# Kernel tuning notes

Hardware: AMD Instinct MI355X
Metric: run time of the kernel (lower is better)

Reference implementation:

```python
"""Hybrid decoder block: parallel gated merge (Griffin-style) of a causal multi-scale pooling mixer (PoolFormer-style) and an HGRN2 gated linear recurrence with state expansion, followed by a dense SwiGLU FFN.

Inputs:  x (BATCH, SEQ, D_MODEL) float32 plus per-layer parameters (leading DEPTH axis).
Output:  (BATCH, SEQ, D_MODEL), final RMSNorm applied.
"""
import jax, jax.numpy as jnp
from jax import lax

D_MODEL = 4096
BATCH = 1
SEQ = 8192
DEPTH = 1

EPS = 1e-6
POOL_WIDTH = D_MODEL // 2
POOL_WINDOWS = (2, 4, 8, 16)
N_POOL_GROUPS = len(POOL_WINDOWS)
POOL_GROUP = POOL_WIDTH // N_POOL_GROUPS
HGRN_WIDTH = D_MODEL // 2
HGRN_HEAD_DIM = 128
HGRN_HEADS = HGRN_WIDTH // HGRN_HEAD_DIM
CHUNK = 64
D_FF = -(-8 * D_MODEL // (3 * 256)) * 256
N_IN = POOL_WIDTH + 4 * HGRN_WIDTH + 2 * D_MODEL
SPLITS = (POOL_WIDTH,
          POOL_WIDTH + HGRN_WIDTH,
          POOL_WIDTH + 2 * HGRN_WIDTH,
          POOL_WIDTH + 3 * HGRN_WIDTH,
          POOL_WIDTH + 4 * HGRN_WIDTH,
          POOL_WIDTH + 4 * HGRN_WIDTH + D_MODEL)


def rms_norm(x, w):
    xf = x.astype(jnp.float32)
    y = xf * lax.rsqrt(jnp.mean(xf * xf, axis=-1, keepdims=True) + EPS)
    return (y * w.astype(jnp.float32)).astype(x.dtype)


def causal_multiscale_pool(z):
    """z: (B,T,POOL_WIDTH) -> (B,T,N_POOL_GROUPS,POOL_GROUP) float32.
    Group g: mean over trailing window POOL_WINDOWS[g] (positions max(0,t-w+1)..t, pad excluded) minus z_t."""
    B, T, _ = z.shape
    zf = z.astype(jnp.float32).reshape(B, T, N_POOL_GROUPS, POOL_GROUP)
    cs = jnp.concatenate([jnp.zeros((B, 1, N_POOL_GROUPS, POOL_GROUP), jnp.float32),
                          jnp.cumsum(zf, axis=1)], axis=1)
    t = jnp.arange(T)
    outs = []
    for gi, w in enumerate(POOL_WINDOWS):
        start = jnp.maximum(t + 1 - w, 0)
        window_sum = cs[:, 1:, gi] - cs[:, start, gi]
        count = (t + 1 - start).astype(jnp.float32)[None, :, None]
        outs.append(window_sum / count)
    pooled = jnp.stack(outs, axis=2)
    return pooled - zf


def hgrn2_chunkwise(q, k, v, log_f):
    """q,k,log_f: (B,T,H,DK); v: (B,T,H,DV), float32.
    S_t = diag(f_t) S_{t-1} + k_t v_t^T,  o_t = S_t^T q_t, with k_t = 1 - f_t. Returns (B,T,H,DV)."""
    B, T, H, DK = q.shape
    DV = v.shape[-1]
    n = T // CHUNK

    def to_chunks(a):
        return a.reshape(B, n, CHUNK, H, a.shape[-1]).transpose(1, 0, 3, 2, 4)

    qc, kc, vc, gc = to_chunks(q), to_chunks(k), to_chunks(v), to_chunks(log_f)
    causal = jnp.tril(jnp.ones((CHUNK, CHUNK), dtype=bool))[:, :, None]

    def step(S, inp):
        qb, kb, vb, gb = inp
        b = jnp.cumsum(gb, axis=2)
        diff = b[:, :, :, None, :] - b[:, :, None, :, :]
        decay = jnp.exp(jnp.where(causal, diff, -jnp.inf))
        scores = jnp.einsum('bhtk,bhtsk,bhsk->bhts', qb, decay, kb)
        o_intra = jnp.einsum('bhts,bhsv->bhtv', scores, vb)
        o_inter = jnp.einsum('bhtk,bhkv->bhtv', qb * jnp.exp(b), S)
        b_end = b[:, :, -1:, :]
        k_dec = kb * jnp.exp(b_end - b)
        S_new = jnp.exp(b_end[:, :, 0, :])[..., None] * S + jnp.einsum('bhsk,bhsv->bhkv', k_dec, vb)
        return S_new, o_intra + o_inter

    S0 = jnp.zeros((B, H, DK, DV), jnp.float32)
    _, ys = lax.scan(step, S0, (qc, kc, vc, gc))
    return ys.transpose(1, 0, 3, 2, 4).reshape(B, T, H, DV)


def setup_inputs(seed: int = 0) -> dict:
    key = jax.random.key(seed)
    ks = jax.random.split(key, 16)
    f32 = jnp.float32

    def dense(k, shape, fan_in):
        return jax.random.normal(k, shape, f32) * (fan_in ** -0.5)

    def gain(k, shape):
        return 1.0 + 0.02 * jax.random.normal(k, shape, f32)

    L = DEPTH
    return {
        "x": jax.random.normal(ks[0], (BATCH, SEQ, D_MODEL), f32),
        "g_mix": gain(ks[1], (L, D_MODEL)),
        "w_in": dense(ks[2], (L, D_MODEL, N_IN), D_MODEL),
        "w_pool_group": dense(ks[3], (L, N_POOL_GROUPS, POOL_GROUP, POOL_GROUP), POOL_GROUP),
        "pool_scale": gain(ks[4], (L, POOL_WIDTH)),
        "lb_param": 0.5 * jax.random.normal(ks[5], (L + 1, HGRN_WIDTH), f32),
        "hgrn_norm": gain(ks[6], (L, HGRN_WIDTH)),
        "w_up_pool": dense(ks[7], (L, POOL_WIDTH, D_MODEL), POOL_WIDTH),
        "w_up_hgrn": dense(ks[8], (L, HGRN_WIDTH, D_MODEL), HGRN_WIDTH),
        "w_out": dense(ks[9], (L, D_MODEL, D_MODEL), D_MODEL),
        "g_ffn": gain(ks[10], (L, D_MODEL)),
        "w_ffn_gate": dense(ks[11], (L, D_MODEL, D_FF), D_MODEL),
        "w_ffn_up": dense(ks[12], (L, D_MODEL, D_FF), D_MODEL),
        "w_ffn_down": dense(ks[13], (L, D_FF, D_MODEL), D_FF),
        "g_final": gain(ks[14], (D_MODEL,)),
    }


def reference(x, g_mix, w_in, w_pool_group, pool_scale, lb_param, hgrn_norm,
              w_up_pool, w_up_hgrn, w_out, g_ffn, w_ffn_gate, w_ffn_up, w_ffn_down, g_final):
    B, T, _ = x.shape
    f32 = jnp.float32
    lower_bounds = jnp.cumsum(jax.nn.softmax(lb_param.astype(f32), axis=0), axis=0)

    def heads(a):
        return a.reshape(B, T, HGRN_HEADS, HGRN_HEAD_DIM)

    h = x
    for l in range(DEPTH):
        u = rms_norm(h, g_mix[l])
        proj = u @ w_in[l]
        z_pool, q, f_logit, i_in, o_gate, gate_a, gate_b = jnp.split(proj, SPLITS, axis=-1)

        pooled = causal_multiscale_pool(z_pool).astype(x.dtype)
        y_pool = jnp.einsum('btng,nge->btne', pooled, w_pool_group[l])
        y_pool = (y_pool * pool_scale[l].reshape(N_POOL_GROUPS, POOL_GROUP)).reshape(B, T, POOL_WIDTH)

        lb = lower_bounds[l]
        f = lb + (1.0 - lb) * jax.nn.sigmoid(f_logit.astype(f32))
        k = 1.0 - f
        log_f = jnp.log(f)
        qh = jax.nn.silu(q.astype(f32))
        o = hgrn2_chunkwise(heads(qh), heads(k), heads(i_in.astype(f32)), heads(log_f))
        o = rms_norm(o, hgrn_norm[l].reshape(HGRN_HEADS, HGRN_HEAD_DIM))
        y_hgrn = (o.reshape(B, T, HGRN_WIDTH) * jax.nn.silu(o_gate.astype(f32))).astype(x.dtype)

        merged = (jax.nn.sigmoid(gate_a) * (y_pool @ w_up_pool[l])
                  + jax.nn.sigmoid(gate_b) * (y_hgrn @ w_up_hgrn[l]))
        h = h + merged @ w_out[l]

        v = rms_norm(h, g_ffn[l])
        h = h + (jax.nn.silu(v @ w_ffn_gate[l]) * (v @ w_ffn_up[l])) @ w_ffn_down[l]

    return rms_norm(h, g_final)
```

## Files before the change

kernel.hip:

```cpp
#include <hip/hip_runtime.h>
#include <cstdio>
#include <cstdint>

#ifndef PROBE_DUP
#define PROBE_DUP -1
#endif
#ifndef PROBE_REPS
#define PROBE_REPS 1
#endif
#ifndef MK_N_LAUNCHES
#define MK_N_LAUNCHES 1
#endif

namespace pg8 {
#define PG8_LAS __attribute__((address_space(3)))
typedef unsigned short bf16_t;
typedef short bf16x8 __attribute__((ext_vector_type(8)));
typedef float f32x4 __attribute__((ext_vector_type(4)));
typedef unsigned u32x4 __attribute__((ext_vector_type(4)));
typedef unsigned u32x2 __attribute__((ext_vector_type(2)));
constexpr int BM = 256, BK = 64, HALF = 128, HTB = HALF * BK * 2  , STAGE_BYTES = 8 * HTB, NXCD = 8, WGM = 8;

__host__ __device__ __forceinline__ int lds_byte(int r, int c) { const int st = (r >> 4) * 2 + (c >> 5), rr = r & 15, cc = c & 31, ob = rr * 64 + cc * 2; return st * 1024 + (ob ^ (((ob >> 9) & 1) << 5)); }
__host__ __device__ __forceinline__ void stage_rc(int b, int& R, int& C) { const int st = b / 1024, sb = b % 1024, swz = sb ^ (((sb >> 9) & 1) << 5); R = (st >> 1) * 16 + swz / 64; C = (st & 1) * 32 + (swz % 64) / 2; }
// ... 205 lines not shown
__device__ __forceinline__ unsigned xb_xcc_id() { return (unsigned)__builtin_amdgcn_s_getreg((3 << 11) | 20) & 0xFu; }
#define XB_SPIN(cond, bar) do { unsigned _sp = 0; while (cond) { __builtin_amdgcn_s_sleep(1); \
    if ((++_sp & 255u) == 0u) { if (xb_ld(&(bar)[XB_TMO])) break; if (_sp > XB_SPIN_CAP) { atomicAdd(&(bar)[XB_TMO], 1u); break; } } } } while (0)
struct XcdBarrier { unsigned* bar; unsigned x; volatile LAS unsigned* st; };
__device__ __forceinline__ XcdBarrier xcd_barrier_post(unsigned* bar, volatile LAS unsigned* st) {
    XcdBarrier b; b.bar = bar; b.x = xb_xcc_id(); b.st = st;
    if (threadIdx.x == 0) (void)xb_add(&bar[XB_XCNT(b.x)], 1u);
    return b;
}
__device__ __forceinline__ void xcd_barrier_complete(unsigned* bar, unsigned x, unsigned& nloc, unsigned& nx) {
    const unsigned G = gridDim.x * gridDim.y * gridDim.z;
    unsigned sum, cnt, mine, sp = 0u;
    for (;;) {
        sum = 0u; cnt = 0u; mine = 0u;
#pragma unroll
        for (unsigned j = 0; j < 16; ++j) { const unsigned c = xb_ld(&bar[XB_XCNT(j)]); sum += c; cnt += (c > 0u) ? 1u : 0u; mine = (j == x) ? c : mine; }
        if (sum == G) break;
        __builtin_amdgcn_s_sleep(1);
        if ((++sp & 255u) == 0u) { if (xb_ld(&bar[XB_TMO])) break; if (sp > XB_SPIN_CAP) { atomicAdd(&bar[XB_TMO], 1u); break; } }
    }
    nloc = mine > 0u ? mine : 1u; nx = cnt > 0u ? cnt : 1u;
}
__device__ __forceinline__ void xcd_barrier(const XcdBarrier& b) {
    asm volatile("s_waitcnt vmcnt(0)" ::: "memory");
    __syncthreads();
    if (threadIdx.x == 0) {
        unsigned* bar = b.bar;
        __builtin_amdgcn_s_waitcnt(0);
        unsigned nloc = b.st[0], nx = b.st[1];
        if (nloc == 0u) { xcd_barrier_complete(bar, b.x, nloc, nx); b.st[0] = nloc; b.st[1] = nx; }
        const unsigned old = xb_add(&bar[XB_XSUB(b.x)], 1u);
        const unsigned gen = old / nloc;
        if (old + 1u == (gen + 1u) * nloc) {
            __builtin_amdgcn_fence(__ATOMIC_RELEASE, "agent");
            asm volatile("s_waitcnt vmcnt(0)" ::: "memory");
            const unsigned og = xb_add(&bar[XB_TOP], 1u);
            const unsigned tg = og / nx;
            if (og + 1u == (tg + 1u) * nx) xb_add(&bar[XB_TOPGEN], 1u);
            else XB_SPIN(xb_ld(&bar[XB_TOPGEN]) == tg, bar);
            __builtin_amdgcn_fence(__ATOMIC_ACQUIRE, "agent");
            xb_add(&bar[XB_XGEN(b.x)], 1u);
            asm volatile("s_waitcnt vmcnt(0)" ::: "memory");
        } else {
            XB_SPIN(xb_ld(&bar[XB_XGEN(b.x)]) == gen, bar);
            __builtin_amdgcn_fence(__ATOMIC_ACQUIRE, "agent");
            asm volatile("s_waitcnt vmcnt(0)" ::: "memory");
        }
    }
    __syncthreads();
}

using pg8::Unit; using pg8::cvt_pk_bf16; using pg8::fsigmoid; using pg8::fsilu; using pg8::bf_lo; using pg8::bf_hi;
constexpr int BM = 256, HALF = 128;

struct EpiProj {
    static constexpr bool PERM = true;
    bf16* PROJ; const float* lbp;
    __device__ __forceinline__ void operator()(const f32x4 (&acc)[2][2][4][2], const Unit& u, int wr, int wc, int fr, int fq) const {
        const int row0 = u.pm * BM + wr * 64 + fr; const int cls = u.pn >> 3;
        int ldc, colt; size_t toff;
        if (cls < 5) { ldc = 2048; colt = (u.pn & 7) * 256; toff = (size_t)(cls + (cls >= 3 ? 1 : 0)) * ((size_t)T * 2048); }
        else { ldc = 4096; colt = (u.pn - (cls < 7 ? 40 : 56)) * 256; toff = (size_t)6 * ((size_t)T * 2048) + (cls < 7 ? (size_t)0 : (size_t)T * 4096); }
        bf16* base = PROJ + toff; bf16* G = PROJ + (size_t)2 * T * 2048; bf16* KK = PROJ + (size_t)3 * T * 2048;
        const int col0 = colt + wc * 32 + 8 * fq;
        if (cls == 2) {
            float lb[2][8];
#pragma unroll
            for (int bj = 0; bj < 2; ++bj) {
                const f32x4 p0a = *(const f32x4*)(lbp + col0 + bj * HALF), p0b = *(const f32x4*)(lbp + col0 + bj * HALF + 4);
                const f32x4 p1a = *(const f32x4*)(lbp + HW + col0 + bj * HALF), p1b = *(const f32x4*)(lbp + HW + col0 + bj * HALF + 4);
#pragma unroll
                for (int j = 0; j < 4; ++j) { lb[bj][j] = __builtin_amdgcn_rcpf(1.0f + __expf(p1a[j] - p0a[j])); lb[bj][4 + j] = __builtin_amdgcn_rcpf(1.0f + __expf(p1b[j] - p0b[j])); }
            }
#pragma unroll
            for (int ai = 0; ai < 2; ++ai)
#pragma unroll
                for (int m = 0; m < 4; ++m) { const size_t ro = (size_t)(row0 + ai * HALF + m * 16) * 2048 + col0;
#pragma unroll
                    for (int bj = 0; bj < 2; ++bj) { float gl[8], kv[8];
#pragma unroll
                        for (int n = 0; n < 2; ++n)
#pragma unroll
                            for (int j = 0; j < 4; ++j) { const float x = fminf(fmaxf(acc[ai][bj][m][n][j], -80.f), 80.f); const float e = __expf(-x); const float sg = __builtin_amdgcn_rcpf(1.0f + e); const float l = lb[bj][4 * n + j];
                                const float f = l + (1.0f - l) * sg; gl[4 * n + j] = __logf(f); kv[4 * n + j] = (1.0f - l) * (e * sg); }
                        pg8::u32x4 w; w.x = cvt_pk_bf16(gl[0], gl[1]); w.y = cvt_pk_bf16(gl[2], gl[3]); w.z = cvt_pk_bf16(gl[4], gl[5]); w.w = cvt_pk_bf16(gl[6], gl[7]);
                        *(pg8::u32x4*)(G + ro + bj * HALF) = w;
                        w.x = cvt_pk_bf16(kv[0], kv[1]); w.y = cvt_pk_bf16(kv[2], kv[3]); w.z = cvt_pk_bf16(kv[4], kv[5]); w.w = cvt_pk_bf16(kv[6], kv[7]);
                        *(pg8::u32x4*)(KK + ro + bj * HALF) = w; } }
            return;
        }
        const int act = (cls == 0 || cls == 3) ? 0 : (cls == 1 || cls == 4) ? 1 : 2;
#pragma unroll
        for (int ai = 0; ai < 2; ++ai)
#pragma unroll
            for (int m = 0; m < 4; ++m) { bf16* rowp = base + (size_t)(row0 + ai * HALF + m * 16) * ldc + col0;
#pragma unroll
                for (int bj = 0; bj < 2; ++bj) { f32x4 v0 = acc[ai][bj][m][0], v1 = acc[ai][bj][m][1];
                    if (act != 0) {
#pragma unroll
                        for (int j = 0; j < 4; ++j) { const float s0 = fsigmoid(v0[j]), s1 = fsigmoid(v1[j]); v0[j] = act == 1 ? v0[j] * s0 : s0; v1[j] = act == 1 ? v1[j] * s1 : s1; } }
                    pg8::u32x4 w; w.x = cvt_pk_bf16(v0[0], v0[1]); w.y = cvt_pk_bf16(v0[2], v0[3]); w.z = cvt_pk_bf16(v1[0], v1[1]); w.w = cvt_pk_bf16(v1[2], v1[3]);
                    *(pg8::u32x4*)(rowp + bj * HALF) = w; } }
    }
};
struct EpiScaleBf16 {
    static constexpr bool PERM = true;
    bf16* O; int ldc; const float* scale;
    __device__ __forceinline__ void operator()(const f32x4 (&acc)[2][2][4][2], const Unit& u, int wr, int wc, int fr, int fq) const {
        const int row0 = u.pm * BM + wr * 64 + fr, col0 = u.pn * BM + wc * 32 + 8 * fq;
        f32x4 sv[2][2];
#pragma unroll
        for (int bj = 0; bj < 2; ++bj)
#pragma unroll
            for (int n = 0; n < 2; ++n) sv[bj][n] = *(const f32x4*)(scale + col0 + bj * HALF + 4 * n);
#pragma unroll
        for (int ai = 0; ai < 2; ++ai)
#pragma unroll
            for (int m = 0; m < 4; ++m) { bf16* rowp = O + (size_t)(row0 + ai * HALF + m * 16) * ldc + col0;
#pragma unroll
                for (int bj = 0; bj < 2; ++bj) { const f32x4 v0 = acc[ai][bj][m][0] * sv[bj][0], v1 = acc[ai][bj][m][1] * sv[bj][1];
                    pg8::u32x4 w; w.x = cvt_pk_bf16(v0[0], v0[1]); w.y = cvt_pk_bf16(v0[2], v0[3]); w.z = cvt_pk_bf16(v1[0], v1[1]); w.w = cvt_pk_bf16(v1[2], v1[3]);
                    *(pg8::u32x4*)(rowp + bj * HALF) = w; } }
    }
};
struct EpiGateF32 {
    static constexpr bool PERM = true;
    float* X; const bf16* GT;
    __device__ __forceinline__ void operator()(const f32x4 (&acc)[2][2][4][2], const Unit& u, int wr, int wc, int fr, int fq) const {
        const int row0 = u.pm * BM + wr * 64 + fr, col0 = u.pn * BM + wc * 32 + 8 * fq;
#pragma unroll
        for (int ai = 0; ai < 2; ++ai)
#pragma unroll
            for (int m = 0; m < 4; ++m) { const size_t ro = (size_t)(row0 + ai * HALF + m * 16) * D + col0;
#pragma unroll
                for (int bj = 0; bj < 2; ++bj) { const pg8::u32x4 gw = *(const pg8::u32x4*)(GT + ro + bj * HALF);
                    f32x4 v0 = acc[ai][bj][m][0], v1 = acc[ai][bj][m][1];
                    v0[0] *= bf_lo(gw.x); v0[1] *= bf_hi(gw.x); v0[2] *= bf_lo(gw.y); v0[3] *= bf_hi(gw.y);
                    v1[0] *= bf_lo(gw.z); v1[1] *= bf_hi(gw.z); v1[2] *= bf_lo(gw.w); v1[3] *= bf_hi(gw.w);
                    *(f32x4*)(X + ro + bj * HALF) = v0; *(f32x4*)(X + ro + bj * HALF + 4) = v1; } }
    }
};
struct EpiGateAddBf16 {
    static constexpr bool PERM = true;
    const float* X; const bf16* GT; bf16* O;
    __device__ __forceinline__ void operator()(const f32x4 (&acc)[2][2][4][2], const Unit& u, int wr, int wc, int fr, int fq) const {
        const int row0 = u.pm * BM + wr * 64 + fr, col0 = u.pn * BM + wc * 32 + 8 * fq;
#pragma unroll
        for (int ai = 0; ai < 2; ++ai)
#pragma unroll
            for (int m = 0; m < 4; ++m) { const size_t ro = (size_t)(row0 + ai * HALF + m * 16) * D + col0;
#pragma unroll
                for (int bj = 0; bj < 2; ++bj) { const pg8::u32x4 gw = *(const pg8::u32x4*)(GT + ro + bj * HALF);
                    const f32x4 x0 = *(const f32x4*)(X + ro + bj * HALF), x1 = *(const f32x4*)(X + ro + bj * HALF + 4);
                    f32x4 v0 = acc[ai][bj][m][0], v1 = acc[ai][bj][m][1];
                    v0[0] = x0[0] + v0[0] * bf_lo(gw.x); v0[1] = x0[1] + v0[1] * bf_hi(gw.x); v0[2] = x0[2] + v0[2] * bf_lo(gw.y); v0[3] = x0[3] + v0[3] * bf_hi(gw.y);
                    v1[0] = x1[0] + v1[0] * bf_lo(gw.z); v1[1] = x1[1] + v1[1] * bf_hi(gw.z); v1[2] = x1[2] + v1[2] * bf_lo(gw.w); v1[3] = x1[3] + v1[3] * bf_hi(gw.w);
                    pg8::u32x4 w; w.x = cvt_pk_bf16(v0[0], v0[1]); w.y = cvt_pk_bf16(v0[2], v0[3]); w.z = cvt_pk_bf16(v1[0], v1[1]); w.w = cvt_pk_bf16(v1[2], v1[3]);
                    *(pg8::u32x4*)(O + ro + bj * HALF) = w; } }
    }
};
template <bool WITH_HB> struct EpiResid {
    static constexpr bool PERM = true;
    const float* R; float* H; bf16* HB; const float* gain; float* SSQ;
    __device__ __forceinline__ void operator()(const f32x4 (&acc)[2][2][4][2], const Unit& u, int wr, int wc, int fr, int fq) const {
        const int row0 = u.pm * BM + wr * 64 + fr, col0 = u.pn * BM + wc * 32 + 8 * fq;
        f32x4 gv[2][2];
        if (WITH_HB) {
// ... 40 lines not shown
        const int row0 = u.pm * BM + wr * 64 + fr, col0 = u.pn * HALF + wc * 32 + 8 * fq;
#pragma unroll
        for (int ai = 0; ai < 2; ++ai)
#pragma unroll
            for (int m = 0; m < 4; ++m) { const int row = row0 + ai * HALF + m * 16; const float r = RS[row - pm_lo * BM];
                float o[8];
#pragma unroll
                for (int n = 0; n < 2; ++n)
#pragma unroll
                    for (int j = 0; j < 4; ++j) { const float gt = acc[ai][0][m][n][j] * r, up = acc[ai][1][m][n][j] * r; o[4 * n + j] = fsilu(gt) * up; }
                pg8::u32x4 w; w.x = cvt_pk_bf16(o[0], o[1]); w.y = cvt_pk_bf16(o[2], o[3]); w.z = cvt_pk_bf16(o[4], o[5]); w.w = cvt_pk_bf16(o[6], o[7]);
                *(pg8::u32x4*)(O + (size_t)row * DFF + col0) = w; }
    }
};

struct Frame {
    LAS unsigned char* lds;
    volatile LAS unsigned* MISC;
    gu32* ctl;
    int tid, lane, wave;
    int vcu, G;
};
__device__ __forceinline__ float wave_sum(float v) {
#pragma unroll
    for (int o = 1; o < 64; o <<= 1) v += __shfl_xor(v, o);
    return v;
}
__device__ __forceinline__ void p0_transpose_item(const float* W, int N, bf16* WT, int ldt, int rowmode, LAS float* scr, int kb, int nb, int lane) {
    const int k0 = 64 * kb, n0 = 32 * nb;
    const int lk = lane >> 3, ln = (lane & 7) * 4;
#pragma unroll
    for (int i = 0; i < 8; ++i) { const int kk = 8 * i + lk; const f32x4 v = *(const GAS f32x4*)(W + (size_t)(k0 + kk) * N + n0 + ln);
        scr[kk * 33 + ln] = v[0]; scr[kk * 33 + ln + 1] = v[1]; scr[kk * 33 + ln + 2] = v[2]; scr[kk * 33 + ln + 3] = v[3]; }
    LDS_WAIT(); asm volatile("" ::: "memory");
    const int c = lane & 7;
#pragma unroll
    for (int j = 0; j < 4; ++j) { const int n = (lane >> 3) + 8 * j; const LAS float* s = scr + (8 * c) * 33 + n;
        v4u o; o.x = pk2(s[0 * 33], s[1 * 33]); o.y = pk2(s[2 * 33], s[3 * 33]); o.z = pk2(s[4 * 33], s[5 * 33]); o.w = pk2(s[6 * 33], s[7 * 33]);
        const int ng = n0 + n; const int row = rowmode == 0 ? ng : ((ng >> 7) * 256 + (rowmode == 2 ? 128 : 0) + (ng & 127));
        *(GAS v4u*)(WT + (size_t)row * ldt + k0 + 8 * c) = o; }
    LDS_WAIT(); asm volatile("" ::: "memory");
}
__device__ __forceinline__ void p0_transpose_matrix(const float* W, int K, int N, bf16* WT, int ldt, int rowmode, LAS float* scr, int gw, int NGW, int lane) {
    const int nblk = N / 32, nitems = (K / 64) * nblk;
    for (int it = gw; it < nitems; it += NGW) p0_transpose_item(W, N, WT, ldt, rowmode, scr, it / nblk, it % nblk, lane);
}

template <int W>
__device__ __forceinline__ void pool_item(const bf16* Z, bf16* P, int t4, int c8) {
    v4u rows[W + 3];
#pragma unroll
    for (int i = 0; i < W + 3; ++i) { const int t = t4 - (W - 1) + i; rows[i] = (t >= 0) ? *(const GAS v4u*)(Z + (size_t)t * PW + c8) : (v4u){0u, 0u, 0u, 0u}; }
    float s[8];
#pragma unroll
    for (int j = 0; j < 8; ++j) s[j] = 0.f;
#pragma unroll
    for (int i = 0; i < W - 1; ++i) { const v4u q = rows[i];
        s[0] += pg8::bf_lo(q.x); s[1] += pg8::bf_hi(q.x); s[2] += pg8::bf_lo(q.y); s[3] += pg8::bf_hi(q.y); s[4] += pg8::bf_lo(q.z); s[5] += pg8::bf_hi(q.z); s[6] += pg8::bf_lo(q.w); s[7] += pg8::bf_hi(q.w); }
#pragma unroll
    for (int r = 0; r < 4; ++r) {
        const v4u q = rows[W - 1 + r]; const float z[8] = {pg8::bf_lo(q.x), pg8::bf_hi(q.x), pg8::bf_lo(q.y), pg8::bf_hi(q.y), pg8::bf_lo(q.z), pg8::bf_hi(q.z), pg8::bf_lo(q.w), pg8::bf_hi(q.w)};
#pragma unroll
        for (int j = 0; j < 8; ++j) s[j] += z[j];
        const int t = t4 + r; const float inv = 1.0f / (float)(t + 1 < W ? t + 1 : W);
        v4u o; o.x = pk2(s[0] * inv - z[0], s[1] * inv - z[1]); o.y = pk2(s[2] * inv - z[2], s[3] * inv - z[3]); o.z = pk2(s[4] * inv - z[4], s[5] * inv - z[5]); o.w = pk2(s[6] * inv - z[6], s[7] * inv - z[7]);
        *(GAS v4u*)(P + (size_t)t * PW + c8) = o;
        const v4u d = rows[r];
        s[0] -= pg8::bf_lo(d.x); s[1] -= pg8::bf_hi(d.x); s[2] -= pg8::bf_lo(d.y); s[3] -= pg8::bf_hi(d.y); s[4] -= pg8::bf_lo(d.z); s[5] -= pg8::bf_hi(d.z); s[6] -= pg8::bf_lo(d.w); s[7] -= pg8::bf_hi(d.w);
    }
}

constexpr int HG_QA = 0, HG_KA = HG_QA + 8704, HG_KDT = HG_KA + 8704, HG_VT = HG_KDT + 10240, HG_ST = HG_VT + 10240, HG_P = HG_ST + 34816, HG_OCT = HG_P + 2560, HG_DEC = HG_OCT + 2048, HG_SSQ = HG_DEC + 512,
              HG_RAW = HG_SSQ + 1024  , HG_YT = HG_RAW + 5 * 8192, HG_END = HG_YT + 8192;
static_assert(HG_END <= RING_BYTES, "HGRN LDS map");
typedef short bf16x8_t __attribute__((ext_vector_type(8)));
__device__ __forceinline__ float dpp_xor_sum16(float x) {
    int v = __builtin_bit_cast(int, x);
    x += __builtin_bit_cast(float, __builtin_amdgcn_update_dpp(0, v, 0xB1, 0xF, 0xF, true)); v = __builtin_bit_cast(int, x);
    x += __builtin_bit_cast(float, __builtin_amdgcn_update_dpp(0, v, 0x4E, 0xF, 0xF, true)); v = __builtin_bit_cast(int, x);
    x += __builtin_bit_cast(float, __builtin_amdgcn_update_dpp(0, v, 0x141, 0xF, 0xF, true)); v = __builtin_bit_cast(int, x);
    x += __builtin_bit_cast(float, __builtin_amdgcn_update_dpp(0, v, 0x140, 0xF, 0xF, true));
    return x;
}
template <bool FULL, int VAR = 0>
__device__ __forceinline__ void hgrn_pass(LAS unsigned char* lds, int h, int sc, const bf16* QS, const bf16* Gl, const bf16* KK, const bf16* Vv, const bf16* OG, const float* hnorm,
                                          float* Ubuf, float* Dtot, const float* Sin, bf16* YH, int tid, int lane, int w) {
    const int k = tid & 127, ro = tid >> 7, fr = lane & 15, q = lane >> 4;
    const int lt = tid >> 4, lc = tid & 15;
    LAS bf16* QA = (LAS bf16*)(lds + HG_QA); LAS bf16* KA = (LAS bf16*)(lds + HG_KA); LAS bf16* KDT = (LAS bf16*)(lds + HG_KDT); LAS bf16* VT = (LAS bf16*)(lds + HG_VT);
    LAS bf16* ST = (LAS bf16*)(lds + HG_ST); LAS bf16* Pm = (LAS bf16*)(lds + HG_P); LAS float* OCT = (LAS float*)(lds + HG_OCT); LAS float* DEC = (LAS float*)(lds + HG_DEC); LAS float* SSQ = (LAS float*)(lds + HG_SSQ);
    LAS bf16* RG = (LAS bf16*)(lds + HG_RAW); LAS bf16* RK = RG + 4096; LAS bf16* RV = RG + 8192; LAS bf16* RQ = RG + 12288; LAS bf16* RO = RG + 16384; LAS bf16* YT = (LAS bf16*)(lds + HG_YT);
    const size_t item = (size_t)(h * 16 + sc);
    f32x4 S[8];
#pragma unroll
    for (int kb = 0; kb < 8; ++kb) {
        if (FULL) {
#pragma unroll
            for (int r = 0; r < 4; ++r) S[kb][r] = Sin[(item << 14) + (size_t)(16 * kb + 4 * q + r) * 128 + 16 * w + fr];
        } else S[kb] = (f32x4){0.f, 0.f, 0.f, 0.f};
    }
    if (FULL) { for (int i = tid; i < 32 * 40; i += 512) Pm[i] = 0; }
    const size_t cb = (size_t)h * HD;
    const int t00 = sc * 512;
    const float hn = FULL ? hnorm[h * HD + 16 * w + fr] : 0.f;
    float btot = 0.f;
    const size_t goff = (size_t)(t00 + lt) * HW + cb + 8 * lc;
    v4u rg = *(const GAS v4u*)(Gl + goff), rk = *(const GAS v4u*)(KK + goff), rv = *(const GAS v4u*)(Vv + goff), rq = (v4u){0u, 0u, 0u, 0u}, rog = (v4u){0u, 0u, 0u, 0u};
    if (FULL) { rq = *(const GAS v4u*)(QS + goff); rog = *(const GAS v4u*)(OG + goff); }
    *(LAS v4u*)(RG + tid * 8) = rg; *(LAS v4u*)(RK + tid * 8) = rk; *(LAS v4u*)(RV + tid * 8) = rv; if (FULL) { *(LAS v4u*)(RQ + tid * 8) = rq; *(LAS v4u*)(RO + tid * 8) = rog; }
    { const size_t g1 = goff + (size_t)32 * HW; rg = *(const GAS v4u*)(Gl + g1); rk = *(const GAS v4u*)(KK + g1); rv = *(const GAS v4u*)(Vv + g1); if (FULL) { rq = *(const GAS v4u*)(QS + g1); rog = *(const GAS v4u*)(OG + g1); } }
    __syncthreads();
#pragma unroll 1
    for (int blk = 0; blk < 16; ++blk) {
        const int t0 = t00 + 32 * blk;
        float c[8]; c[0] = bf2f(RG[(8 * ro) * 128 + k]);
#pragma unroll
        for (int j = 1; j < 8; ++j) c[j] = c[j - 1] + bf2f(RG[(8 * ro + j) * 128 + k]);
        OCT[ro * 128 + k] = c[7];
        __syncthreads();
        if (FULL && blk > 0 && !(VAR & 1)) *(GAS v4u*)(YH + goff + (size_t)(32 * (blk - 1)) * HW) = *(const LAS v4u*)(YT + tid * 8);
        const float o0 = OCT[k], o1 = OCT[128 + k], o2 = OCT[256 + k], o3 = OCT[384 + k];
        const float off = (ro > 0 ? o0 : 0.f) + (ro > 1 ? o1 : 0.f) + (ro > 2 ? o2 : 0.f); const float b32 = (o0 + o1) + (o2 + o3);
        btot += b32;
        { unsigned kdw[4], vw[4];
#pragma unroll
          for (int j = 0; j < 8; j += 2) {
              const float b0 = off + c[j], b1 = off + c[j + 1]; const float k0 = bf2f(RK[(8 * ro + j) * 128 + k]), k1 = bf2f(RK[(8 * ro + j + 1) * 128 + k]);
              kdw[j >> 1] = pk2(k0 * __expf(b32 - b0), k1 * __expf(b32 - b1)); vw[j >> 1] = (unsigned)RV[(8 * ro + j) * 128 + k] | ((unsigned)RV[(8 * ro + j + 1) * 128 + k] << 16);
              if (FULL && !(VAR & 8)) { const float e0 = __expf(b0), e1 = __expf(b1); const float i0 = __expf(fminf(-b0, 80.f)), i1 = __expf(fminf(-b1, 80.f));
                  QA[(8 * ro + j) * 136 + k] = (bf16)f2bf(bf2f(RQ[(8 * ro + j) * 128 + k]) * e0); QA[(8 * ro + j + 1) * 136 + k] = (bf16)f2bf(bf2f(RQ[(8 * ro + j + 1) * 128 + k]) * e1);
                  KA[(8 * ro + j) * 136 + k] = (bf16)f2bf(k0 * i0); KA[(8 * ro + j + 1) * 136 + k] = (bf16)f2bf(k1 * i1); }
          }
          *(LAS v4u*)(KDT + k * 40 + 8 * ro) = (v4u){kdw[0], kdw[1], kdw[2], kdw[3]};
          *(LAS v4u*)(VT + k * 40 + 8 * ro) = (v4u){vw[0], vw[1], vw[2], vw[3]}; }
        if (ro == 0) DEC[k] = __expf(b32);
        unsigned short og[8];
        if (FULL) {
#pragma unroll
            for (int kb = 0; kb < 8; ++kb) { v2u wv; wv.x = pk2(S[kb][0], S[kb][1]); wv.y = pk2(S[kb][2], S[kb][3]); *(LAS v2u*)(ST + (16 * w + fr) * 136 + 16 * kb + 4 * q) = wv; }
#pragma unroll
            for (int tb = 0; tb < 2; ++tb)
#pragma unroll
                for (int r = 0; r < 4; ++r) og[tb * 4 + r] = RO[(16 * tb + 4 * q + r) * 128 + 16 * w + fr];
        }
        __syncthreads();
        if (blk < 15) {
            *(LAS v4u*)(RG + tid * 8) = rg; *(LAS v4u*)(RK + tid * 8) = rk; *(LAS v4u*)(RV + tid * 8) = rv; if (FULL) { *(LAS v4u*)(RQ + tid * 8) = rq; *(LAS v4u*)(RO + tid * 8) = rog; }
            if (blk < 14) { const size_t g2 = goff + (size_t)(32 * (blk + 2)) * HW; rg = *(const GAS v4u*)(Gl + g2); rk = *(const GAS v4u*)(KK + g2); rv = *(const GAS v4u*)(Vv + g2); if (FULL) { rq = *(const GAS v4u*)(QS + g2); rog = *(const GAS v4u*)(OG + g2); } }
        }
        f32x4 oacc[2] = {(f32x4){0.f, 0.f, 0.f, 0.f}, (f32x4){0.f, 0.f, 0.f, 0.f}};
        const bf16x8_t bV = *(const LAS bf16x8_t*)(VT + (16 * w + fr) * 40 + 8 * q);
        if (FULL) {
            if (w < 3 && !(VAR & 2)) {
                const int tb = w > 0 ? 1 : 0, sb = w > 1 ? 1 : 0; f32x4 pa = (f32x4){0.f, 0.f, 0.f, 0.f};
#pragma unroll
                for (int kk = 0; kk < 4; ++kk) { const bf16x8_t a = *(const LAS bf16x8_t*)(QA + (16 * tb + fr) * 136 + 32 * kk + 8 * q); const bf16x8_t b = *(const LAS bf16x8_t*)(KA + (16 * sb + fr) * 136 + 32 * kk + 8 * q);
                    pa = __builtin_amdgcn_mfma_f32_16x16x32_bf16(a, b, pa, 0, 0, 0); }
#pragma unroll
                for (int r = 0; r < 4; ++r) { const int t = 16 * tb + 4 * q + r, s_ = 16 * sb + fr; Pm[t * 40 + s_] = (bf16)f2bf(s_ <= t ? pa[r] : 0.f); }
            }
            if (!(VAR & 4))
#pragma unroll
            for (int tb = 0; tb < 2; ++tb)
#pragma unroll
                for (int kk = 0; kk < 4; ++kk) { const bf16x8_t a = *(const LAS bf16x8_t*)(QA + (16 * tb + fr) * 136 + 32 * kk + 8 * q); const bf16x8_t b = *(const LAS bf16x8_t*)(ST + (16 * w + fr) * 136 + 32 * kk + 8 * q);
                    oacc[tb] = __builtin_amdgcn_mfma_f32_16x16x32_bf16(a, b, oacc[tb], 0, 0, 0); }
        }
#pragma unroll
        for (int kb = 0; kb < 8; ++kb) { const f32x4 d4 = *(const LAS f32x4*)(DEC + 16 * kb + 4 * q); const bf16x8_t a = *(const LAS bf16x8_t*)(KDT + (16 * kb + fr) * 40 + 8 * q);
            S[kb] = __builtin_amdgcn_mfma_f32_16x16x32_bf16(a, bV, S[kb] * d4, 0, 0, 0); }
        __syncthreads();
        if (FULL) {
#pragma unroll
            for (int tb = 0; tb < 2; ++tb) { const bf16x8_t a = *(const LAS bf16x8_t*)(Pm + (16 * tb + fr) * 40 + 8 * q); oacc[tb] = __builtin_amdgcn_mfma_f32_16x16x32_bf16(a, bV, oacc[tb], 0, 0, 0); }
            if (VAR & 1) { asm volatile("" :: "v"(oacc[0]), "v"(oacc[1])); } else {
            float ssv[8];
#pragma unroll
            for (int tb = 0; tb < 2; ++tb)
#pragma unroll
                for (int r = 0; r < 4; ++r) ssv[tb * 4 + r] = dpp_xor_sum16(oacc[tb][r] * oacc[tb][r]);
            if (fr == 0) {
#pragma unroll
                for (int tb = 0; tb < 2; ++tb)
#pragma unroll
                    for (int r = 0; r < 4; ++r) SSQ[(16 * tb + 4 * q + r) * 8 + w] = ssv[tb * 4 + r]; }
            __syncthreads();
#pragma unroll
            for (int tb = 0; tb < 2; ++tb)
#pragma unroll
                for (int r = 0; r < 4; ++r) { const int t = 16 * tb + 4 * q + r; const f32x4 p0 = *(const LAS f32x4*)(SSQ + t * 8), p1 = *(const LAS f32x4*)(SSQ + t * 8 + 4);
                    const float tot = ((p0[0] + p0[1]) + (p0[2] + p0[3])) + ((p1[0] + p1[1]) + (p1[2] + p1[3])); const float rinv = __builtin_amdgcn_rsqf(tot * (1.0f / HD) + EPS);
                    YT[t * 128 + 16 * w + fr] = (bf16)f2bf(oacc[tb][r] * rinv * hn * bf2f(og[tb * 4 + r])); }
            }
        }
    }
    if (FULL && !(VAR & 1)) { __syncthreads(); *(GAS v4u*)(YH + goff + (size_t)(32 * 15) * HW) = *(const LAS v4u*)(YT + tid * 8); }
    if (!FULL) {
#pragma unroll
        for (int kb = 0; kb < 8; ++kb)
#pragma unroll
            for (int r = 0; r < 4; ++r) Ubuf[(item << 14) + (size_t)(16 * kb + 4 * q + r) * 128 + 16 * w + fr] = S[kb][r];
        if (ro == 0) Dtot[item * 128 + k] = __expf(btot);
    }
    __syncthreads();
}

struct Args { const float* in[15]; float* out; unsigned char* ws; int ph_lo, ph_hi, li, pad; };

__global__ void __launch_bounds__(NWAVES * 64, 2) fwd(Args args) {
    extern __shared__ __attribute__((aligned(16))) unsigned char lds[];
    Frame F;
    F.lds = (LAS unsigned char*)lds;
    F.MISC = (volatile LAS unsigned*)(F.lds + MISC_OFF);
    F.tid = threadIdx.x; F.lane = F.tid & 63; F.wave = __builtin_amdgcn_readfirstlane(F.tid >> 6);
    F.G = gridDim.x; { const int bx = blockIdx.x; F.vcu = (F.G % 8 == 0) ? (bx % 8) * (F.G / 8) + bx / 8 : bx; }
    unsigned char* ws = args.ws;
    F.ctl = (gu32*)(ws + WS_CTL);
    const float* x = args.in[0]; const float* g_mix = args.in[1]; const float* w_in = args.in[2]; const float* w_pg = args.in[3]; const float* pool_scale = args.in[4];
    const float* lb_param = args.in[5]; const float* hgrn_norm = args.in[6]; const float* w_up_pool = args.in[7]; const float* w_up_hgrn = args.in[8]; const float* w_out = args.in[9];
    const float* g_ffn = args.in[10]; const float* w_gate = args.in[11]; const float* w_up = args.in[12]; const float* w_down = args.in[13]; const float* g_final = args.in[14];
    float* out = args.out;
    bf16* WinT = (bf16*)(ws + WS_WIN); bf16* WpgT = (bf16*)(ws + WS_WPG); bf16* WupT = (bf16*)(ws + WS_WUP); bf16* WuhT = (bf16*)(ws + WS_WUH); bf16* WoT = (bf16*)(ws + WS_WO);
    bf16* WguT = (bf16*)(ws + WS_WGU); bf16* WdT = (bf16*)(ws + WS_WD);
    bf16* U = (bf16*)(ws + WS_U); bf16* MG = U;
    bf16* Zb = (bf16*)(ws + WS_Z); bf16* QSb = (bf16*)(ws + WS_QS); bf16* Gb = (bf16*)(ws + WS_G); bf16* KKb = (bf16*)(ws + WS_KK); bf16* Vb = (bf16*)(ws + WS_V); bf16* OGb = (bf16*)(ws + WS_OG);
    bf16* GAb = (bf16*)(ws + WS_GA); bf16* GBb = (bf16*)(ws + WS_GB); bf16* ACT = (bf16*)(ws + WS_ACT);
    bf16* Pb = (bf16*)(ws + WS_P); bf16* YP = (bf16*)(ws + WS_YP); bf16* YH = (bf16*)(ws + WS_YH); bf16* H1B = (bf16*)(ws + WS_H1B);
    float* HU = (float*)(ws + WS_HU); float* HS = (float*)(ws + WS_HS); float* HDt = (float*)(ws + WS_HD); float* SSQ1 = (float*)(ws + WS_SSQ1); float* SSQ2 = (float*)(ws + WS_SSQ2); float* RS1 = (float*)(ws + WS_RS1);

    for (int u = F.tid; u < (LDS_BYTES - LDSCTL_OFF) / 4; u += NWAVES * 64) ((LAS unsigned*)(F.lds + LDSCTL_OFF))[u] = 0u;
    __syncthreads();
    XcdBarrier bar; bar.bar = (unsigned*)(F.ctl + 4096); bar.x = 0; bar.st = nullptr;
    if (N_LAUNCHES == 1) bar = xcd_barrier_post((unsigned*)(F.ctl + 4096), F.MISC + 8);
#define GRID_BAR() do { if (N_LAUNCHES == 1) xcd_barrier(bar); } while (0)
    const int lo = args.ph_lo, hi = args.ph_hi;
#define IN(k) (lo <= (k) && (k) < hi)
#define BOTH(k) (IN(k) && IN((k) + 1))
    const int gw = F.vcu * NWAVES + F.wave, NGW = F.G * NWAVES;
    const int gt = F.vcu * (NWAVES * 64) + F.tid, NGT = F.G * NWAVES * 64;

    if (IN(0)) {
        LAS float* scr = (LAS float*)(F.lds + RING_OFF + F.wave * 16384);
        p0_transpose_matrix(w_in, D, NIN, WinT, D, 0, scr, gw, NGW, F.lane);
#pragma unroll 1
        for (int gi = 0; gi < 4; ++gi) p0_transpose_matrix(w_pg + (size_t)gi * 512 * 512, 512, 512, WpgT + (size_t)gi * 512 * 512, 512, 0, scr, gw, NGW, F.lane);
        p0_transpose_matrix(w_up_pool, PW, D, WupT, PW, 0, scr, gw, NGW, F.lane);
        p0_transpose_matrix(w_up_hgrn, HW, D, WuhT, HW, 0, scr, gw, NGW, F.lane);
        p0_transpose_matrix(w_out, D, D, WoT, D, 0, scr, gw, NGW, F.lane);
        p0_transpose_matrix(w_gate, D, DFF, WguT, D, 1, scr, gw, NGW, F.lane);
        p0_transpose_matrix(w_up, D, DFF, WguT, D, 2, scr, gw, NGW, F.lane);
        p0_transpose_matrix(w_down, DFF, D, WdT, DFF, 0, scr, gw, NGW, F.lane);
        for (int m = gw; m < T; m += NGW) {
            const GAS f32x4* xr = (const GAS f32x4*)(x + (size_t)m * D) + F.lane; const GAS f32x4* gr = (const GAS f32x4*)g_mix + F.lane;
            f32x4 v[16]; float s = 0.f;
#pragma unroll
            for (int j = 0; j < 16; ++j) { v[j] = xr[64 * j]; s += (v[j][0] * v[j][0] + v[j][1] * v[j][1]) + (v[j][2] * v[j][2] + v[j][3] * v[j][3]); }
            const float r = 1.0f / sqrtf(wave_sum(s) * (1.0f / D) + EPS);
            GAS v2u* o8 = (GAS v2u*)(U + (size_t)m * D) + F.lane;
#pragma unroll
            for (int j = 0; j < 16; ++j) { const f32x4 gg = gr[64 * j]; v2u w; w.x = pk2(v[j][0] * r * gg[0], v[j][1] * r * gg[1]); w.y = pk2(v[j][2] * r * gg[2], v[j][3] * r * gg[3]); o8[64 * j] = w; }
        }
        if (BOTH(0)) GRID_BAR();
    }
    if (IN(1)) {
        pg8::Gemm g{U, WinT, T, NIN, D, D, D, 0, 0}; pg8::StaticOrder S; S.init(T, NIN, F.G, (int)blockIdx.x);
        EpiProj E{Zb, lb_param};
        pg8::gemm_phase<EpiProj, pg8::StaticOrder, true, true>(F.lds + RING_OFF, g, S, E);
        if (BOTH(1)) GRID_BAR();
    }
    if (IN(2)) {
        for (int it = gw; it < (T / 4) * 4; it += NGW) {
            const int t4 = (it >> 2) * 4, gi = it & 3, c8 = gi * 512 + F.lane * 8;
            if (gi == 0) pool_item<2>(Zb, Pb, t4, c8); else if (gi == 1) pool_item<4>(Zb, Pb, t4, c8); else if (gi == 2) pool_item<8>(Zb, Pb, t4, c8); else pool_item<16>(Zb, Pb, t4, c8);
        }
        for (int b = F.vcu; b < NH * 16; b += F.G)
            hgrn_pass<false>(F.lds + RING_OFF, b >> 4, b & 15, QSb, Gb, KKb, Vb, OGb, hgrn_norm, HU, HDt, HS, YH, F.tid, F.lane, F.wave);
        if (BOTH(2)) GRID_BAR();
    }
    if (IN(3)) {
        pg8::Gemm g{Pb, WpgT, T, PW, 512, PW, 512, 1, 512}; pg8::StaticOrder S; S.init(T, PW, F.G, (int)blockIdx.x);
        EpiScaleBf16 E{YP, PW, pool_scale};
        pg8::gemm_phase<EpiScaleBf16, pg8::StaticOrder, true, true>(F.lds + RING_OFF, g, S, E);
        for (int e = gt; e < NH * HD * HD; e += NGT) {
            const int h = e >> 14, kv = e & 16383, k = kv >> 7; float Sc = 0.f;
#pragma unroll
            for (int sc = 0; sc < 16; ++sc) { const size_t it = (size_t)(h * 16 + sc); HS[(it << 14) + kv] = Sc; Sc = HDt[it * 128 + k] * Sc + HU[(it << 14) + kv]; }
        }
        if (BOTH(3)) GRID_BAR();
    }
    if (IN(4)) {
        for (int b = F.vcu; b < NH * 16; b += F.G)
            hgrn_pass<true>(F.lds + RING_OFF, b >> 4, b & 15, QSb, Gb, KKb, Vb, OGb, hgrn_norm, HU, HDt, HS, YH, F.tid, F.lane, F.wave);
        { pg8::Gemm g{YP, WupT, T, D, PW, PW, PW, 0, 0}; pg8::StaticOrder S; S.init(T, D, F.G, (int)blockIdx.x);
          EpiGateF32 E{out, GAb};
          pg8::gemm_phase<EpiGateF32, pg8::StaticOrder, true, true>(F.lds + RING_OFF, g, S, E); }
        if (BOTH(4)) GRID_BAR();
    }
    if (IN(5)) {
        { pg8::Gemm g{YH, WuhT, T, D, HW, HW, HW, 0, 0}; pg8::StaticOrder S; S.init(T, D, F.G, (int)blockIdx.x);
          EpiGateAddBf16 E{out, GBb, MG};
          pg8::gemm_phase<EpiGateAddBf16, pg8::StaticOrder, true, true>(F.lds + RING_OFF, g, S, E); }
        if (BOTH(5)) GRID_BAR();
    }
    if (IN(6)) {
        pg8::Gemm g{MG, WoT, T, D, D, D, D, 0, 0}; pg8::StaticOrder S; S.init(T, D, F.G, (int)blockIdx.x);
        EpiResid<true> E{x, out, H1B, g_ffn, SSQ1};
        pg8::gemm_phase<EpiResid<true>, pg8::StaticOrder, true, true>(F.lds + RING_OFF, g, S, E);
        if (BOTH(6)) GRID_BAR();
    }
    if (IN(7)) {
    }
    if (IN(8)) {
        pg8::Gemm g{H1B, WguT, T, 2 * DFF, D, D, D, 0, 0}; pg8::StaticOrder S; S.init(T, 2 * DFF, F.G, (int)blockIdx.x);
        LAS float* rsl = (LAS float*)(F.lds + RS_OFF);
        { pg8::Unit u0; int pm_lo = 1 << 30, pm_hi = -1;
          for (int i = 0; S.next(i, u0); ++i) { pm_lo = u0.pm < pm_lo ? u0.pm : pm_lo; pm_hi = u0.pm > pm_hi ? u0.pm : pm_hi; }
          for (int pmx = pm_lo; pmx <= pm_hi && pmx < pm_lo + RS_PANELS; ++pmx)
              for (int r = F.tid; r < 256; r += NWAVES * 64) { float sq = 0.f;
#pragma unroll 8
                  for (int p = 0; p < 64; ++p) sq += SSQ1[(size_t)p * T + pmx * 256 + r];
                  rsl[(pmx - pm_lo) * 256 + r] = 1.0f / sqrtf(sq * (1.0f / D) + EPS); }
          __syncthreads();
          EpiSwiGLU E{ACT, rsl, pm_lo};
          pg8::gemm_phase<EpiSwiGLU, pg8::StaticOrder, true, true>(F.lds + RING_OFF, g, S, E); }
        if (BOTH(8)) GRID_BAR();
    }
    if (IN(9)) {
        pg8::Gemm g{ACT, WdT, T, D, DFF, DFF, DFF, 0, 0}; pg8::StaticOrder S; S.init(T, D, F.G, (int)blockIdx.x);
        EpiResid<false> E{out, out, nullptr, nullptr, SSQ2};
        pg8::gemm_phase<EpiResid<false>, pg8::StaticOrder, true, true>(F.lds + RING_OFF, g, S, E);
        if (BOTH(9)) GRID_BAR();
    }
    if (IN(10)) {
        for (int m = gw; m < T; m += NGW) {
            const float r = 1.0f / sqrtf(wave_sum(SSQ2[(size_t)F.lane * T + m]) * (1.0f / D) + EPS);
            GAS f32x4* orow = (GAS f32x4*)(out + (size_t)m * D) + F.lane; const GAS f32x4* gr = (const GAS f32x4*)g_final + F.lane;
#pragma unroll
            for (int j = 0; j < 16; ++j) { const f32x4 v = orow[64 * j]; const f32x4 gg = gr[64 * j]; orow[64 * j] = v * r * gg; }
        }
    }
#if PROBE_DUP >= 11
    if (IN(11)) {
        pg8::Gemm g{U, WinT, T, NIN, D, D, D, 0, 0}; pg8::StaticOrder S; S.init(T, NIN, F.G, (int)blockIdx.x);
        EpiNull E{};
        pg8::gemm_phase<EpiNull, pg8::StaticOrder, true, true>(F.lds + RING_OFF, g, S, E);
    }
    if (IN(12)) {
        pg8::Gemm g{ACT, WdT, T, D, DFF, DFF, DFF, 0, 0}; pg8::StaticOrder S; S.init(T, D, F.G, (int)blockIdx.x);
        EpiNull E{};
        pg8::gemm_phase<EpiNull, pg8::StaticOrder, true, true>(F.lds + RING_OFF, g, S, E);
    }
    if (IN(14)) { for (int b = F.vcu; b < NH * 16; b += F.G) hgrn_pass<true>(F.lds + RING_OFF, b >> 4, b & 15, QSb, Gb, KKb, Vb, OGb, hgrn_norm, HU, HDt, HS, YH, F.tid, F.lane, F.wave); }
    if (IN(15)) { for (int b = F.vcu; b < NH * 16; b += F.G) hgrn_pass<false>(F.lds + RING_OFF, b >> 4, b & 15, QSb, Gb, KKb, Vb, OGb, hgrn_norm, HU, HDt, HS, YH, F.tid, F.lane, F.wave); }
    if (IN(16)) { for (int it = gw; it < (T / 4) * 4; it += NGW) { const int t4 = (it >> 2) * 4, gi = it & 3, c8 = gi * 512 + F.lane * 8;
            if (gi == 0) pool_item<2>(Zb, Pb, t4, c8); else if (gi == 1) pool_item<4>(Zb, Pb, t4, c8); else if (gi == 2) pool_item<8>(Zb, Pb, t4, c8); else pool_item<16>(Zb, Pb, t4, c8); } }
#endif
#undef IN
#undef BOTH
#undef GRID_BAR
}

extern "C" void kernel_launch(void* const* d_in, const int* in_sizes, int n_in, void* d_out, int out_size, void* d_ws, size_t ws_size, hipStream_t stream) {
    static int grid = 0;
    if (grid == 0) {
        if (n_in != 15 || in_sizes[0] != T * D || out_size != T * D || ws_size < WS_END) { fprintf(stderr, "kernel_launch: unexpected shapes: n_in %d in0 %d out %d ws %zu (need %zu)\n", n_in, n_in > 0 ? in_sizes[0] : -1, out_size, ws_size, (size_t)WS_END); grid = -1; return; }
        int dev = 0, cus = 0, per_cu = 0;
        if (hipGetDevice(&dev) != hipSuccess || hipDeviceGetAttribute(&cus, hipDeviceAttributeMultiprocessorCount, dev) != hipSuccess) { grid = -1; return; }
        if (hipFuncSetAttribute((const void*)fwd, hipFuncAttributeMaxDynamicSharedMemorySize, LDS_BYTES) != hipSuccess) { fprintf(stderr, "kernel_launch: hipFuncSetAttribute failed\n"); grid = -1; return; }
        if (hipOccupancyMaxActiveBlocksPerMultiprocessor(&per_cu, (const void*)fwd, NWAVES * 64, LDS_BYTES) != hipSuccess || per_cu < 1) fprintf(stderr, "kernel_launch: occupancy query says %d\n", per_cu);
        (void)hipGetLastError();
        grid = cus;
    }
    if (grid < 0) return;
    if (hipMemsetAsync((char*)d_ws + WS_CTL, 0, CTL_ZERO_BYTES, stream) != hipSuccess) return;
    Args a{};
    for (int i = 0; i < 15; ++i) a.in[i] = (const float*)d_in[i];
    a.out = (float*)d_out; a.ws = (unsigned char*)d_ws;
    for (int li = 0; li < N_LAUNCHES; ++li) {
        a.ph_lo = (N_LAUNCHES == NPHASE) ? li : 0; a.ph_hi = (N_LAUNCHES == NPHASE) ? li + 1 : NPHASE; a.li = li;
        hipLaunchKernelGGL(fwd, dim3(grid), dim3(NWAVES * 64), LDS_BYTES, stream, a);
        const hipError_t le = hipPeekAtLastError();
        if (le != hipSuccess) { fprintf(stderr, "kernel_launch: launch %d failed: %s\n", li, hipGetErrorName(le)); break; }
    }
    if (N_LAUNCHES == NPHASE && PROBE_DUP >= 0) {
        a.ph_lo = PROBE_DUP; a.ph_hi = PROBE_DUP + 1; a.li = 0;
        for (int rep = 0; rep < PROBE_REPS; ++rep) hipLaunchKernelGGL(fwd, dim3(grid), dim3(NWAVES * 64), LDS_BYTES, stream, a);
    }
}
```

Before: 3.730 ms.

## Move w_down transpose into idle blocks of FFN gate/up phase; use exp2 math

The w_down weight transpose moves out of the setup phase into phase 8. It now runs on blocks that have fewer GEMM tiles there, using spare capacity from tile-count imbalance. The recurrence now keeps gate logs in base 2 and uses hardware exp2 in place of __expf, which removes a multiply per exponential. Several bf16 conversions become paired cvt_pk_bf16 calls. Risks: the transpose must finish before phase 9 reads WdT (there is a grid barrier between them), the changed clamp bounds shift numerics, and the transpose path depends on the tile-count arithmetic.

```diff
diff --git a/kernel.hip b/kernel.hip
--- a/kernel.hip
+++ b/kernel.hip
@@ -311,7 +311,7 @@
                         for (int n = 0; n < 2; ++n)
 #pragma unroll
                             for (int j = 0; j < 4; ++j) { const float x = fminf(fmaxf(acc[ai][bj][m][n][j], -80.f), 80.f); const float e = __expf(-x); const float sg = __builtin_amdgcn_rcpf(1.0f + e); const float l = lb[bj][4 * n + j];
-                                const float f = l + (1.0f - l) * sg; gl[4 * n + j] = __logf(f); kv[4 * n + j] = (1.0f - l) * (e * sg); }
+                                const float f = l + (1.0f - l) * sg; gl[4 * n + j] = __log2f(f); kv[4 * n + j] = (1.0f - l) * (e * sg); }
                         pg8::u32x4 w; w.x = cvt_pk_bf16(gl[0], gl[1]); w.y = cvt_pk_bf16(gl[2], gl[3]); w.z = cvt_pk_bf16(gl[4], gl[5]); w.w = cvt_pk_bf16(gl[6], gl[7]);
                         *(pg8::u32x4*)(G + ro + bj * HALF) = w;
                         w.x = cvt_pk_bf16(kv[0], kv[1]); w.y = cvt_pk_bf16(kv[2], kv[3]); w.z = cvt_pk_bf16(kv[4], kv[5]); w.w = cvt_pk_bf16(kv[6], kv[7]);
@@ -518,6 +518,7 @@
     x += __builtin_bit_cast(float, __builtin_amdgcn_update_dpp(0, v, 0x140, 0xF, 0xF, true));
     return x;
 }
+#define EX2(x) __builtin_amdgcn_exp2f(x)
 template <bool FULL, int VAR = 0>
 __device__ __forceinline__ void hgrn_pass(LAS unsigned char* lds, int h, int sc, const bf16* QS, const bf16* Gl, const bf16* KK, const bf16* Vv, const bf16* OG, const float* hnorm,
                                           float* Ubuf, float* Dtot, const float* Sin, bf16* YH, int tid, int lane, int w) {
@@ -562,18 +563,19 @@
 #pragma unroll
           for (int j = 0; j < 8; j += 2) {
               const float b0 = off + c[j], b1 = off + c[j + 1]; const float k0 = bf2f(RK[(8 * ro + j) * 128 + k]), k1 = bf2f(RK[(8 * ro + j + 1) * 128 + k]);
-              kdw[j >> 1] = pk2(k0 * __expf(b32 - b0), k1 * __expf(b32 - b1)); vw[j >> 1] = (unsigned)RV[(8 * ro + j) * 128 + k] | ((unsigned)RV[(8 * ro + j + 1) * 128 + k] << 16);
-              if (FULL && !(VAR & 8)) { const float e0 = __expf(b0), e1 = __expf(b1); const float i0 = __expf(fminf(-b0, 80.f)), i1 = __expf(fminf(-b1, 80.f));
-                  QA[(8 * ro + j) * 136 + k] = (bf16)f2bf(bf2f(RQ[(8 * ro + j) * 128 + k]) * e0); QA[(8 * ro + j + 1) * 136 + k] = (bf16)f2bf(bf2f(RQ[(8 * ro + j + 1) * 128 + k]) * e1);
-                  KA[(8 * ro + j) * 136 + k] = (bf16)f2bf(k0 * i0); KA[(8 * ro + j + 1) * 136 + k] = (bf16)f2bf(k1 * i1); }
+              kdw[j >> 1] = cvt_pk_bf16(k0 * EX2(b32 - b0), k1 * EX2(b32 - b1)); vw[j >> 1] = (unsigned)RV[(8 * ro + j) * 128 + k] | ((unsigned)RV[(8 * ro + j + 1) * 128 + k] << 16);
+              if (FULL && !(VAR & 8)) { const float e0 = EX2(b0), e1 = EX2(b1); const float i0 = EX2(fminf(-b0, 120.f)), i1 = EX2(fminf(-b1, 120.f));
+                  const unsigned qw = cvt_pk_bf16(bf2f(RQ[(8 * ro + j) * 128 + k]) * e0, bf2f(RQ[(8 * ro + j + 1) * 128 + k]) * e1), kw = cvt_pk_bf16(k0 * i0, k1 * i1);
+                  QA[(8 * ro + j) * 136 + k] = (bf16)qw; QA[(8 * ro + j + 1) * 136 + k] = (bf16)(qw >> 16);
+                  KA[(8 * ro + j) * 136 + k] = (bf16)kw; KA[(8 * ro + j + 1) * 136 + k] = (bf16)(kw >> 16); }
           }
           *(LAS v4u*)(KDT + k * 40 + 8 * ro) = (v4u){kdw[0], kdw[1], kdw[2], kdw[3]};
           *(LAS v4u*)(VT + k * 40 + 8 * ro) = (v4u){vw[0], vw[1], vw[2], vw[3]}; }
-        if (ro == 0) DEC[k] = __expf(b32);
+        if (ro == 0) DEC[k] = EX2(b32);
         unsigned short og[8];
         if (FULL) {
 #pragma unroll
-            for (int kb = 0; kb < 8; ++kb) { v2u wv; wv.x = pk2(S[kb][0], S[kb][1]); wv.y = pk2(S[kb][2], S[kb][3]); *(LAS v2u*)(ST + (16 * w + fr) * 136 + 16 * kb + 4 * q) = wv; }
+            for (int kb = 0; kb < 8; ++kb) { v2u wv; wv.x = cvt_pk_bf16(S[kb][0], S[kb][1]); wv.y = cvt_pk_bf16(S[kb][2], S[kb][3]); *(LAS v2u*)(ST + (16 * w + fr) * 136 + 16 * kb + 4 * q) = wv; }
 #pragma unroll
             for (int tb = 0; tb < 2; ++tb)
 #pragma unroll
@@ -593,7 +595,8 @@
                 for (int kk = 0; kk < 4; ++kk) { const bf16x8_t a = *(const LAS bf16x8_t*)(QA + (16 * tb + fr) * 136 + 32 * kk + 8 * q); const bf16x8_t b = *(const LAS bf16x8_t*)(KA + (16 * sb + fr) * 136 + 32 * kk + 8 * q);
                     pa = __builtin_amdgcn_mfma_f32_16x16x32_bf16(a, b, pa, 0, 0, 0); }
 #pragma unroll
-                for (int r = 0; r < 4; ++r) { const int t = 16 * tb + 4 * q + r, s_ = 16 * sb + fr; Pm[t * 40 + s_] = (bf16)f2bf(s_ <= t ? pa[r] : 0.f); }
+                for (int r = 0; r < 4; r += 2) { const int t = 16 * tb + 4 * q + r, s_ = 16 * sb + fr; const unsigned pw = cvt_pk_bf16(s_ <= t ? pa[r] : 0.f, s_ <= t + 1 ? pa[r + 1] : 0.f);
+                    Pm[t * 40 + s_] = (bf16)pw; Pm[(t + 1) * 40 + s_] = (bf16)(pw >> 16); }
             }
             if (!(VAR & 4))
 #pragma unroll
@@ -622,11 +625,13 @@
                     for (int r = 0; r < 4; ++r) SSQ[(16 * tb + 4 * q + r) * 8 + w] = ssv[tb * 4 + r]; }
             __syncthreads();
 #pragma unroll
-            for (int tb = 0; tb < 2; ++tb)
+            for (int tb = 0; tb < 2; ++tb) { float yv[4];
 #pragma unroll
                 for (int r = 0; r < 4; ++r) { const int t = 16 * tb + 4 * q + r; const f32x4 p0 = *(const LAS f32x4*)(SSQ + t * 8), p1 = *(const LAS f32x4*)(SSQ + t * 8 + 4);
                     const float tot = ((p0[0] + p0[1]) + (p0[2] + p0[3])) + ((p1[0] + p1[1]) + (p1[2] + p1[3])); const float rinv = __builtin_amdgcn_rsqf(tot * (1.0f / HD) + EPS);
-                    YT[t * 128 + 16 * w + fr] = (bf16)f2bf(oacc[tb][r] * rinv * hn * bf2f(og[tb * 4 + r])); }
+                    yv[r] = oacc[tb][r] * rinv * hn * bf2f(og[tb * 4 + r]); }
+                const unsigned y01 = cvt_pk_bf16(yv[0], yv[1]), y23 = cvt_pk_bf16(yv[2], yv[3]); const int tq = 16 * tb + 4 * q, cv_ = 16 * w + fr;
+                YT[tq * 128 + cv_] = (bf16)y01; YT[(tq + 1) * 128 + cv_] = (bf16)(y01 >> 16); YT[(tq + 2) * 128 + cv_] = (bf16)y23; YT[(tq + 3) * 128 + cv_] = (bf16)(y23 >> 16); }
             }
         }
     }
@@ -636,11 +641,12 @@
         for (int kb = 0; kb < 8; ++kb)
 #pragma unroll
             for (int r = 0; r < 4; ++r) Ubuf[(item << 14) + (size_t)(16 * kb + 4 * q + r) * 128 + 16 * w + fr] = S[kb][r];
-        if (ro == 0) Dtot[item * 128 + k] = __expf(btot);
+        if (ro == 0) Dtot[item * 128 + k] = EX2(btot);
     }
     __syncthreads();
 }
 
+#undef EX2
 struct Args { const float* in[15]; float* out; unsigned char* ws; int ph_lo, ph_hi, li, pad; };
 
 __global__ void __launch_bounds__(NWAVES * 64, 2) fwd(Args args) {
@@ -685,7 +691,6 @@
         p0_transpose_matrix(w_out, D, D, WoT, D, 0, scr, gw, NGW, F.lane);
         p0_transpose_matrix(w_gate, D, DFF, WguT, D, 1, scr, gw, NGW, F.lane);
         p0_transpose_matrix(w_up, D, DFF, WguT, D, 2, scr, gw, NGW, F.lane);
-        p0_transpose_matrix(w_down, DFF, D, WdT, DFF, 0, scr, gw, NGW, F.lane);
         for (int m = gw; m < T; m += NGW) {
             const GAS f32x4* xr = (const GAS f32x4*)(x + (size_t)m * D) + F.lane; const GAS f32x4* gr = (const GAS f32x4*)g_mix + F.lane;
             f32x4 v[16]; float s = 0.f;
@@ -748,6 +753,11 @@
     }
     if (IN(8)) {
         pg8::Gemm g{H1B, WguT, T, 2 * DFF, D, D, D, 0, 0}; pg8::StaticOrder S; S.init(T, 2 * DFF, F.G, (int)blockIdx.x);
+        { pg8::Unit ux; int nun = 0; while (S.next(nun, ux)) ++nun;
+          const int nmax = (32 * 86 + F.G - 1) / F.G; const int nspare = (nmax * F.G - 32 * 86);
+          if (nun < nmax && nspare > 0) { LAS float* scr = (LAS float*)(F.lds + RING_OFF + F.wave * 16384);
+              p0_transpose_matrix(w_down, DFF, D, WdT, DFF, 0, scr, ((int)blockIdx.x - (F.G - nspare)) * NWAVES + F.wave, nspare * NWAVES, F.lane); }
+          else if (nspare == 0) { LAS float* scr = (LAS float*)(F.lds + RING_OFF + F.wave * 16384); p0_transpose_matrix(w_down, DFF, D, WdT, DFF, 0, scr, gw, NGW, F.lane); } }
         LAS float* rsl = (LAS float*)(F.lds + RS_OFF);
         { pg8::Unit u0; int pm_lo = 1 << 30, pm_hi = -1;
           for (int i = 0; S.next(i, u0); ++i) { pm_lo = u0.pm < pm_lo ? u0.pm : pm_lo; pm_hi = u0.pm > pm_hi ? u0.pm : pm_hi; }
```

After: 3.739 ms (median of 3 runs). About the same (+0.2%).
